# Performance work log

Measured on AMD Instinct MI355X. Metric: run time of the kernel, lower is better.

## Reference

```python
import jax, jax.numpy as jnp
from jax import lax

D_MODEL = 2048
BATCH = 4
SEQ = 4096
DEPTH = 2

MEM_LEN = 256
HEAD_DIM = 128
MIX_W = D_MODEL
MEM_HEADS = 4
MEM_W = MEM_HEADS * HEAD_DIM
POOL_W = MIX_W - MEM_W
POOL_WINDOWS = (2, 4, 8, 16)
POOL_GROUPS = len(POOL_WINDOWS)
POOL_GC = POOL_W // POOL_GROUPS
NSA_W = MIX_W - MEM_W
NSA_HEADS = NSA_W // HEAD_DIM
NSA_KV_HEADS = 4
NSA_GROUP = NSA_HEADS // NSA_KV_HEADS
NSA_KV_W = NSA_KV_HEADS * HEAD_DIM
CMP_LEN = 32
CMP_STRIDE = 16
CMP_HID = 256
SEL_LEN = 64
SEL_TOPK = 16
WINDOW = 512
Q_CHUNK = 32
ROT_DIM = HEAD_DIM // 4
ROPE_THETA = 500000.0
NORM_EPS = 1e-6
FORCE_SCORE = 1e4
NEG_INF = -1e30


def rmsnorm(x, g):
    xf = x.astype(jnp.float32)
    y = xf * lax.rsqrt(jnp.mean(xf * xf, axis=-1, keepdims=True) + NORM_EPS)
    return (y * g.astype(jnp.float32)).astype(x.dtype)


def rope(x, pos):
    half = ROT_DIM // 2
    inv = ROPE_THETA ** (-jnp.arange(half, dtype=jnp.float32) * 2.0 / ROT_DIM)
    ang = pos.astype(jnp.float32)[..., None] * inv
    cos = jnp.cos(ang)[:, :, None, :]
    sin = jnp.sin(ang)[:, :, None, :]
    xr = x[..., :ROT_DIM].astype(jnp.float32)
    x1, x2 = xr[..., :half], xr[..., half:]
    rot = jnp.concatenate([x1 * cos - x2 * sin, x2 * cos + x1 * sin], axis=-1)
    return jnp.concatenate([rot.astype(x.dtype), x[..., ROT_DIM:]], axis=-1)


def masked_softmax(s, mask):
    s = jnp.where(mask, s.astype(jnp.float32), NEG_INF)
    p = jax.nn.softmax(s, axis=-1)
    return jnp.where(mask, p, 0.0)


def memory_attention(q, mem, mem_g, w_mem_kv):
    b, m, _ = mem.shape
    mn = rmsnorm(mem, mem_g)
    kv = (mn @ w_mem_kv).reshape(b, m, 2, MEM_HEADS, HEAD_DIM)
    k, v = kv[:, :, 0], kv[:, :, 1]
    s = jnp.einsum('bshd,bmhd->bhsm', q, k).astype(jnp.float32)
    p = jax.nn.softmax(s, axis=-1).astype(v.dtype)
    o = jnp.einsum('bhsm,bmhd->bshd', p, v)
    return o.reshape(q.shape[0], q.shape[1], MEM_W)


def multiscale_pool(u, w_pool, scale):
    b, s, _ = u.shape
    ug = u.reshape(b, s, POOL_GROUPS, POOL_GC)
    t1 = jnp.arange(1, s + 1, dtype=jnp.float32)[None, :, None]
    outs = []
    for gi, win in enumerate(POOL_WINDOWS):
        v = ug[:, :, gi].astype(jnp.float32)
        c = jnp.cumsum(v, axis=1)
        c_lag = jnp.pad(c, ((0, 0), (win, 0), (0, 0)))[:, :s]
        outs.append((c - c_lag) / jnp.minimum(t1, float(win)) - v)
    pooled = jnp.stack(outs, axis=2).astype(u.dtype)
    mixed = jnp.einsum('bsgc,gcd->bsgd', pooled, w_pool).reshape(b, s, POOL_W)
    return mixed * scale


def nsa_shared_kv(h, kv_norm_g, w_kv, cmp_pe, cmp_w1, cmp_w2, positions):
    b, s, _ = h.shape
    hn = rmsnorm(h, kv_norm_g)
    kv = (hn @ w_kv).reshape(b, s, 6, NSA_KV_HEADS, HEAD_DIM)
    k_c, v_c, k_s, v_s, k_w, v_w = [kv[:, :, i] for i in range(6)]
    k_s = rope(k_s, positions)
    k_w = rope(k_w, positions)
    n_cmp = (s - CMP_LEN) // CMP_STRIDE + 1
    blk = jnp.arange(n_cmp)[:, None] * CMP_STRIDE + jnp.arange(CMP_LEN)[None, :]

    def compress(z, pe, w1, w2):
        zb = z[:, blk] + pe[None, None, :, None, :]
        zb = zb.transpose(0, 1, 3, 2, 4).reshape(b, n_cmp, NSA_KV_HEADS, CMP_LEN * HEAD_DIM)
        return jax.nn.silu(zb @ w1) @ w2

    k_cmp = compress(k_c, cmp_pe[0], cmp_w1[0], cmp_w2[0])
    v_cmp = compress(v_c, cmp_pe[1], cmp_w1[1], cmp_w2[1])
    k_cmp = rope(k_cmp, positions[:, blk[:, -1]])
    n_sel = s // SEL_LEN
    k_blk = k_s.reshape(b, n_sel, SEL_LEN, NSA_KV_HEADS, HEAD_DIM).transpose(0, 3, 1, 2, 4)
    v_blk = v_s.reshape(b, n_sel, SEL_LEN, NSA_KV_HEADS, HEAD_DIM).transpose(0, 3, 1, 2, 4)
    pad = ((0, 0), (WINDOW, 0), (0, 0), (0, 0))
    return (k_cmp, v_cmp, k_blk, v_blk, jnp.pad(k_w, pad), jnp.pad(v_w, pad))


def nsa_attention(q, gates, k_cmp, v_cmp, k_blk, v_blk, k_win, v_win):
    b, s, _, _ = q.shape
    n_cmp = k_cmp.shape[1]
    n_sel = k_blk.shape[2]
    n_top = min(SEL_TOPK, n_sel)
    G, R, L = NSA_KV_HEADS, NSA_GROUP, SEL_LEN
    cmp_start = jnp.arange(n_cmp) * CMP_STRIDE
    cmp_end = cmp_start + CMP_LEN - 1
    sel_start = jnp.arange(n_sel) * SEL_LEN
    ov = (jnp.minimum(cmp_end[:, None], sel_start[None, :] + L - 1)
          - jnp.maximum(cmp_start[:, None], sel_start[None, :]) + 1)
    overlap = jnp.maximum(ov, 0).astype(jnp.float32) / CMP_LEN
    bi = jnp.arange(b)[:, None, None, None]
    gi = jnp.arange(G)[None, :, None, None]
    jsel = jnp.arange(n_sel)

    def chunk(c):
        t0 = c * Q_CHUNK
        t = t0 + jnp.arange(Q_CHUNK)
        qc = lax.dynamic_slice_in_dim(q, t0, Q_CHUNK, axis=1).reshape(b, Q_CHUNK, G, R, HEAD_DIM)
        gc = lax.dynamic_slice_in_dim(gates, t0, Q_CHUNK, axis=1).reshape(b, Q_CHUNK, G, R, 3)
        sc = jnp.einsum('bqgrd,bngd->bgrqn', qc, k_cmp)
        p_cmp = masked_softmax(sc, cmp_end[None, :] <= t[:, None])
        o_cmp = jnp.einsum('bgrqn,bngd->bqgrd', p_cmp.astype(v_cmp.dtype), v_cmp)
        imp = jnp.einsum('bgrqn,nj->bgqj', p_cmp, overlap)
        cur = t // L
        forced = (jsel[None, :] == 0) | (jsel[None, :] == cur[:, None]) | (jsel[None, :] == cur[:, None] - 1)
        ok = sel_start[None, :] <= t[:, None]
        score = jnp.where(ok, jnp.where(forced, FORCE_SCORE, imp), NEG_INF)
        _, idx = lax.top_k(score, n_top)
        k_sel = k_blk[bi, gi, idx].reshape(b, G, Q_CHUNK, n_top * L, HEAD_DIM)
        v_sel = v_blk[bi, gi, idx].reshape(b, G, Q_CHUNK, n_top * L, HEAD_DIM)
        key_pos = (idx[..., None] * L + jnp.arange(L)).reshape(b, G, 1, Q_CHUNK, n_top * L)
        ss = jnp.einsum('bqgrd,bgqmd->bgrqm', qc, k_sel)
        p_sel = masked_softmax(ss, key_pos <= t[None, None, None, :, None])
        o_sel = jnp.einsum('bgrqm,bgqmd->bqgrd', p_sel.astype(v_sel.dtype), v_sel)
        kw = lax.dynamic_slice_in_dim(k_win, t0, WINDOW + Q_CHUNK, axis=1)
        vw = lax.dynamic_slice_in_dim(v_win, t0, WINDOW + Q_CHUNK, axis=1)
        spos = t0 - WINDOW + jnp.arange(WINDOW + Q_CHUNK)
        dist = t[:, None] - spos[None, :]
        win_ok = (dist >= 0) & (dist < WINDOW) & (spos[None, :] >= 0)
        sw = jnp.einsum('bqgrd,bsgd->bgrqs', qc, kw)
        p_w = masked_softmax(sw, win_ok)
        o_win = jnp.einsum('bgrqs,bsgd->bqgrd', p_w.astype(vw.dtype), vw)
        return gc[..., 0:1] * o_cmp + gc[..., 1:2] * o_sel + gc[..., 2:3] * o_win

    out = lax.map(chunk, jnp.arange(s // Q_CHUNK))
    return jnp.moveaxis(out, 0, 1).reshape(b, s, NSA_W)


def pool_layer(x, mem, norm_g, w_in, w_pool, pool_scale, mem_g, w_mem_kv, w_out):
    b, s, _ = x.shape
    h = rmsnorm(x, norm_g)
    proj = h @ w_in
    u, zu, qm, zm = jnp.split(proj, [POOL_W, 2 * POOL_W, 2 * POOL_W + MEM_W], axis=-1)
    y_pool = multiscale_pool(u, w_pool, pool_scale) * jax.nn.silu(zu)
    qm = qm.reshape(b, s, MEM_HEADS, HEAD_DIM) * (HEAD_DIM ** -0.5)
    y_mem = memory_attention(qm, mem, mem_g, w_mem_kv) * jax.nn.silu(zm)
    return x + jnp.concatenate([y_pool, y_mem], axis=-1) @ w_out


def nsa_layer(x, mem, positions, norm_g, w_in, mem_g, w_mem_kv, w_out, shared):
    b, s, _ = x.shape
    h = rmsnorm(x, norm_g)
    proj = h @ w_in
    o1 = NSA_W
    o2 = o1 + 3 * NSA_HEADS
    o3 = o2 + NSA_W
    o4 = o3 + MEM_W
    q, gl, zq, qm, zm = jnp.split(proj, [o1, o2, o3, o4], axis=-1)
    q = rope(q.reshape(b, s, NSA_HEADS, HEAD_DIM), positions) * (HEAD_DIM ** -0.5)
    gates = jax.nn.sigmoid(gl.reshape(b, s, NSA_HEADS, 3))
    y_nsa = nsa_attention(q, gates, *shared) * jax.nn.silu(zq)
    qm = qm.reshape(b, s, MEM_HEADS, HEAD_DIM) * (HEAD_DIM ** -0.5)
    y_mem = memory_attention(qm, mem, mem_g, w_mem_kv) * jax.nn.silu(zm)
    return x + jnp.concatenate([y_nsa, y_mem], axis=-1) @ w_out


def setup_inputs(seed: int = 0) -> dict:
    key = jax.random.key(seed)
    ks = jax.random.split(key, 20)
    n_a = DEPTH // 2
    n_b = DEPTH - n_a
    f32 = jnp.float32

    def w(k, shape, fan_in):
        return jax.random.normal(k, shape, f32) * (fan_in ** -0.5)

    def gain(k, shape):
        return 1.0 + 0.05 * jax.random.normal(k, shape, f32)

    x = jax.random.normal(ks[0], (BATCH, SEQ, D_MODEL), f32)
    mem = jax.random.normal(ks[1], (BATCH, MEM_LEN, D_MODEL), f32)
    offs = jax.random.randint(ks[2], (BATCH, 1), 0, 1024, dtype=jnp.int32)
    positions = (offs + jnp.arange(SEQ, dtype=jnp.int32)[None, :]).astype(jnp.int32)
    b_in_w = 2 * NSA_W + 3 * NSA_HEADS + 2 * MEM_W
    return {
        "x": x,
        "mem": mem,
        "positions": positions,
        "norm_g": gain(ks[3], (DEPTH, D_MODEL)),
        "mem_norm_g": gain(ks[4], (DEPTH, D_MODEL)),
        "w_mem_kv": w(ks[5], (DEPTH, D_MODEL, 2 * MEM_W), D_MODEL),
        "w_out": w(ks[6], (DEPTH, MIX_W, D_MODEL), MIX_W),
        "a_w_in": w(ks[7], (n_a, D_MODEL, 2 * POOL_W + 2 * MEM_W), D_MODEL),
        "a_w_pool": w(ks[8], (n_a, POOL_GROUPS, POOL_GC, POOL_GC), POOL_GC),
        "a_pool_scale": gain(ks[9], (n_a, POOL_W)),
        "b_w_in": w(ks[10], (n_b, D_MODEL, b_in_w), D_MODEL),
        "kv_norm_g": gain(ks[11], (D_MODEL,)),
        "w_kv": w(ks[12], (D_MODEL, 6 * NSA_KV_W), D_MODEL),
        "cmp_pe": 0.1 * jax.random.normal(ks[13], (2, CMP_LEN, HEAD_DIM), f32),
        "cmp_w1": w(ks[14], (2, CMP_LEN * HEAD_DIM, CMP_HID), CMP_LEN * HEAD_DIM),
        "cmp_w2": w(ks[15], (2, CMP_HID, HEAD_DIM), CMP_HID),
        "final_g": gain(ks[16], (D_MODEL,)),
    }


def reference(x, mem, positions, norm_g, mem_norm_g, w_mem_kv, w_out, a_w_in, a_w_pool,
              a_pool_scale, b_w_in, kv_norm_g, w_kv, cmp_pe, cmp_w1, cmp_w2, final_g):
    n_a = DEPTH // 2
    h = x
    shared = None
    for layer in range(DEPTH):
        if layer < n_a:
            h = pool_layer(h, mem, norm_g[layer], a_w_in[layer], a_w_pool[layer],
                           a_pool_scale[layer], mem_norm_g[layer], w_mem_kv[layer], w_out[layer])
        else:
            if layer == n_a:
                shared = nsa_shared_kv(h, kv_norm_g, w_kv, cmp_pe, cmp_w1, cmp_w2, positions)
            h = nsa_layer(h, mem, positions, norm_g[layer], b_w_in[layer - n_a],
                          mem_norm_g[layer], w_mem_kv[layer], w_out[layer], shared)
    return rmsnorm(h, final_g)
```

## Files before the change

### kernel.hip

```cpp
#include <hip/hip_runtime.h>
#include <hip/hip_cooperative_groups.h>
#include <cstdio>
#include <cstdint>
namespace cg = cooperative_groups;

#define LAS __attribute__((address_space(3)))
typedef unsigned short bf16;
typedef unsigned v4u __attribute__((ext_vector_type(4)));
typedef unsigned v2u __attribute__((ext_vector_type(2)));
typedef float f32x4 __attribute__((ext_vector_type(4)));
typedef float f32x2 __attribute__((ext_vector_type(2)));
typedef float f32x16 __attribute__((ext_vector_type(16)));
typedef short bf16x8 __attribute__((ext_vector_type(8)));
typedef short s16x4 __attribute__((ext_vector_type(4)));

constexpr int NB = 4, SEQ = 4096, DM = 2048, MTOK = NB * SEQ;
constexpr int MEMLEN = 256, HD = 128;
constexpr int POOLW = 1536, MEMW = 512, NSAW = 1536, NHEAD = 12, NKVH = 4;
constexpr int N1 = 4096;
constexpr int NKV = 3072;
constexpr int N4 = 7424;
constexpr int NCMP = 255, CMPHID = 256;
constexpr float EPS = 1e-6f;
constexpr float LOG2E = 1.4426950408889634f;
// ... 889 lines not shown
    { const float* xin = F.fin(IX_X); const float* memin = F.fin(IX_MEM);
      constexpr int NROWS = MTOK + NB * MEMLEN;
      for (int m = gw; m < NROWS; m += 4 * NGW) {
          f32x4 a[8], b[8], c[8], d[8];
          const int m1 = m + NGW, m2 = m + 2 * NGW, m3 = m + 3 * NGW;
#define RSRC(mm) ((mm) < MTOK ? xin + (size_t)(mm) * DM : memin + (size_t)((mm) - MTOK) * DM)
#define RFIN(mm, v) do { if ((mm) < MTOK) rms_finish(v, norm_g, XN + (size_t)(mm) * DM, lane); else rms_finish(v, nullptr, MEMN + (size_t)((mm) - MTOK) * DM, lane); } while (0)
          rms_load(RSRC(m), a, lane);
          if (m1 < NROWS) rms_load(RSRC(m1), b, lane);
          if (m2 < NROWS) rms_load(RSRC(m2), c, lane);
          if (m3 < NROWS) rms_load(RSRC(m3), d, lane);
          RFIN(m, a);
          if (m1 < NROWS) RFIN(m1, b);
          if (m2 < NROWS) RFIN(m2, c);
          if (m3 < NROWS) RFIN(m3, d);
#undef RSRC
#undef RFIN
      } }
    const int gt = F.vcu * NTHREADS + tid, NGT = F.G * NTHREADS; const int* positions = (const int*)F.ptr(IX_POS);
    float* ROPE = WSP(float, WS_ROPE); float* ROPEC = WSP(float, WS_ROPEC);
    {
    for (int i = gt; i < MTOK * 16; i += NGT) { const int tok = i >> 4, fi = i & 15;
        const float ang = (float)positions[tok] * rope_inv(fi); float c, s; sincos_acc(ang, c, s);
        ROPE[tok * 32 + fi] = c; ROPE[tok * 32 + 16 + fi] = s; }
    for (int i = gt; i < NB * 256 * 16; i += NGT) { const int bn = i >> 4, fi = i & 15, b = bn >> 8, n = bn & 255;
        float c = 1.f, s = 0.f;
        if (n < NCMP) { const float ang = (float)positions[b * SEQ + 16 * n + 31] * rope_inv(fi); sincos_acc(ang, c, s); }
        ROPEC[bn * 32 + fi] = c; ROPEC[bn * 32 + 16 + fi] = s; }
    }
    { v4u z = {0u, 0u, 0u, 0u};
      v4u* p = (v4u*)(W4T + (size_t)7204 * DM); for (int i = gt; i < 220 * DM / 8; i += NGT) p[i] = z;
      for (int g = 0; g < 4; ++g) { v4u* q = (v4u*)(WPT + (size_t)g * 512 * 384 + 384 * 384); for (int i = gt; i < 128 * 384 / 8; i += NGT) q[i] = z; }
      v4u* kvp = (v4u*)(WSP(bf16, WS_KVB) + (size_t)MTOK * NKV); for (int i = gt; i < 32 * NKV / 8; i += NGT) kvp[i] = z;
      for (int b = 0; b < NB; ++b) { v4u* k = (v4u*)(WSP(bf16, WS_KCMP) + (size_t)(b * 256 + 255) * 512); v4u* v = (v4u*)(WSP(bf16, WS_VCMP) + (size_t)(b * 256 + 255) * 512);
          for (int i = gt; i < 512 / 8; i += NGT) { k[i] = z; v[i] = z; } } }
    __syncthreads();
    for (int item = F.vcu; item < 64; item += F.G) {
        const int ks = item & 7, kv = (item >> 3) & 1, j = (item >> 4) * 64 + lane; const float* pe = F.fin(IX_CMP_PE) + kv * 4096; const float* w1 = cmp_w1 + (size_t)kv * 4096 * 256;
        float a = 0.f; const int kb = ks * 512 + F.wave * 64;
#pragma unroll 8
        for (int k = kb; k < kb + 64; ++k) a = fmaf(pe[k], w1[(size_t)k * 256 + j], a);
        LAS float* red = (LAS float*)F.lds;
        red[F.wave * 64 + lane] = a; __syncthreads();
        if (F.wave == 0) { float t = 0.f; for (int w = 0; w < 8; ++w) t += red[w * 64 + lane]; WSP(float, WS_CBIAS)[(ks * 2 + kv) * 256 + j] = t; }
        __syncthreads();
    }
}

__device__ __forceinline__ void st_bf4(bf16* p, f32x4 v) { v2u w; w.x = cvtpk(v[0], v[1]); w.y = cvtpk(v[2], v[3]); *(v2u*)p = w; }
__device__ __forceinline__ f32x4 silu4(f32x4 v) { return (f32x4){silu_f(v[0]), silu_f(v[1]), silu_f(v[2]), silu_f(v[3])}; }
__device__ __forceinline__ void p2_pool(Frame& F) {
    unsigned char* ws = F.ptr(IX_WS);
    {
        const float* SL = (const float*)(ws + WS_C + 48 * MiB); bf16* MKV0 = WSP(bf16, WS_MKV);
        const int gt0 = F.vcu * NTHREADS + F.tid(), NGT0 = F.G * NTHREADS;
        for (int i = gt0; i < 1024 * 1024 / 4; i += NGT0) { f32x4 a = *(const f32x4*)(SL + (size_t)i * 4);
#pragma unroll
            for (int z = 1; z < 8; ++z) a += *(const f32x4*)(SL + (size_t)z * 1024 * 1024 + (size_t)i * 4);
            st_bf4(MKV0 + (size_t)i * 4, a); }
    }
    const bf16* PROJ = WSP(bf16, WS_A); bf16* POOLED = WSP(bf16, WS_C);
    const int gt = F.vcu * NTHREADS + F.tid(), NGT = F.G * NTHREADS;
    constexpr int NV = POOLW / 8;
    for (int idx = gt; idx < (MTOK / 32) * NV; idx += NGT) {
        const int vec = idx % NV, chunk = idx / NV, g = vec / 48, win = 2 << g;
        const int row0 = chunk * 32, tb0 = row0 & (SEQ - 1);
        const bf16* up = PROJ + (size_t)row0 * N1 + vec * 8;
        float S[8];
#pragma unroll
        for (int e = 0; e < 8; ++e) S[e] = 0.f;
        for (int i = 1; i < win; ++i) if (tb0 - i >= 0) { const v4u w = *(const v4u*)(up - (size_t)i * N1);
            S[0] += bflo(w.x); S[1] += bfhi(w.x); S[2] += bflo(w.y); S[3] += bfhi(w.y); S[4] += bflo(w.z); S[5] += bfhi(w.z); S[6] += bflo(w.w); S[7] += bfhi(w.w); }
        for (int t = 0; t < 32; ++t) {
            const v4u w = *(const v4u*)(up + (size_t)t * N1);
            float u[8] = {bflo(w.x), bfhi(w.x), bflo(w.y), bfhi(w.y), bflo(w.z), bfhi(w.z), bflo(w.w), bfhi(w.w)};
            const int tb = tb0 + t; const float inv = 1.0f / (float)(tb + 1 < win ? tb + 1 : win);
            float o[8];
#pragma unroll
            for (int e = 0; e < 8; ++e) { S[e] += u[e]; o[e] = S[e] * inv - u[e]; }
            v4u ow; ow.x = pk2(o[0], o[1]); ow.y = pk2(o[2], o[3]); ow.z = pk2(o[4], o[5]); ow.w = pk2(o[6], o[7]);
            *(v4u*)(POOLED + (size_t)(row0 + t) * POOLW + vec * 8) = ow;
            if (tb - win + 1 >= 0) { const v4u x = *(const v4u*)(up + (ptrdiff_t)(t - win + 1) * N1);
                S[0] -= bflo(x.x); S[1] -= bfhi(x.x); S[2] -= bflo(x.y); S[3] -= bfhi(x.y); S[4] -= bflo(x.z); S[5] -= bfhi(x.z); S[6] -= bflo(x.w); S[7] -= bfhi(x.w); }
        }
    }
}

struct SchedLin {
    int nM, nN, nz, G, c, wgm;
    const char* A; const char* B; size_t a_pm, a_z, b_pn, b_z;
    int xM, xN; const char* XA; const char* XB; size_t xa_pm, xb_pn;
    __device__ __forceinline__ bool next(int i, pg8::Unit& u) const {
        const long L = (long)i * G + c; const int per = nM * nN; const long tot = (long)per * nz;
        if (L < tot) { const int z = (int)(L / per); int pm, pn; pg8::tile_swz((int)(L % per), nM, nN, wgm, pm, pn);
            u.pm = pm; u.pn = pn; u.z = z; u.kind = 0; u.a = A + pm * a_pm + z * a_z; u.b = B + pn * b_pn + z * b_z; return true; }
        const long X = L - tot; if (X >= (long)xM * xN) return false;
        u.pm = (int)(X / xN); u.pn = (int)(X % xN); u.z = 0; u.kind = 1; u.a = XA + u.pm * xa_pm; u.b = XB + u.pn * xb_pn; return true;
    }
};
struct SchedCmp {
    int G, c; const char* KV; const char* W;
    __device__ __forceinline__ bool next(int i, pg8::Unit& u) const {
        const int L = i * G + c; if (L >= 256) return false;
        const int pm = L & 15, kv = (L >> 4) & 1, ks = L >> 5, b = pm >> 2, g = pm & 3;
        u.pm = pm; u.pn = 0; u.z = ks * 2 + kv; u.kind = 0;
        u.a = KV + ((size_t)((kv * 4 + b) * 4 + g) * SEQ * 128 + ks * 512) * 2;
        u.b = W + ((size_t)kv * 256 * 4096 + ks * 512) * 2;
        return true;
    }
};

#define EPI_ROWS(ai, m) (u.pm * 256 + (ai) * 128 + wr * 64 + (m) * 16 + fr)
#define EPI_COL(bj, n) ((bj) * 128 + wc * 32 + (n) * 16 + fq * 4)
typedef f32x4 acc_t[2][2][4][2];

#define EPI_C8(bj) (64 * wc + 32 * (bj) + 8 * fq)
__device__ __forceinline__ void st_bf8(bf16* p, f32x4 a, f32x4 b) { v4u w; w.x = cvtpk(a[0], a[1]); w.y = cvtpk(a[2], a[3]); w.z = cvtpk(b[0], b[1]); w.w = cvtpk(b[2], b[3]); *(v4u*)p = w; }
struct Epi1 {
    static constexpr bool PERM = true;
    bf16* proj;
    struct State {};
    __device__ __forceinline__ void begin(acc_t& acc, State&, const pg8::Unit&, int, int, int, int) const {
#pragma unroll
        for (int a = 0; a < 2; ++a)
#pragma unroll
            for (int b = 0; b < 2; ++b)
#pragma unroll
                for (int m = 0; m < 4; ++m)
#pragma unroll
                    for (int n = 0; n < 2; ++n) acc[a][b][m][n] = (f32x4){0.f, 0.f, 0.f, 0.f};
    }
    __device__ __forceinline__ void operator()(const acc_t& acc, State&, const pg8::Unit& u, int wr, int wc, int fr, int fq) const {
        const bool act = (u.pn >= 6 && u.pn < 12) || u.pn >= 14;
#pragma unroll
        for (int ai = 0; ai < 2; ++ai)
#pragma unroll
            for (int m = 0; m < 4; ++m) { bf16* rowp = proj + (size_t)EPI_ROWS(ai, m) * N1 + u.pn * 256;
#pragma unroll
                for (int bj = 0; bj < 2; ++bj) { f32x4 v0 = acc[ai][bj][m][0], v1 = acc[ai][bj][m][1]; if (act) { v0 = silu4(v0); v1 = silu4(v1); } st_bf8(rowp + EPI_C8(bj), v0, v1); } }
    }
};
struct Epi3 {
    static constexpr bool PERM = true;
    const float* scale; const bf16* proj; bf16* y0;
    struct State {};
    __device__ __forceinline__ void begin(acc_t& acc, State&, const pg8::Unit&, int, int, int, int) const {
#pragma unroll
        for (int a = 0; a < 2; ++a)
#pragma unroll
            for (int b = 0; b < 2; ++b)
#pragma unroll
                for (int m = 0; m < 4; ++m)
#pragma unroll
                    for (int n = 0; n < 2; ++n) acc[a][b][m][n] = (f32x4){0.f, 0.f, 0.f, 0.f};
    }
    __device__ __forceinline__ void operator()(const acc_t& acc, State&, const pg8::Unit& u, int wr, int wc, int fr, int fq) const {
        const int g = u.z;
#pragma unroll
        for (int ai = 0; ai < 2; ++ai)
#pragma unroll
            for (int m = 0; m < 4; ++m) { const size_t row = EPI_ROWS(ai, m);
#pragma unroll
                for (int bj = 0; bj < 2; ++bj) { const int d = u.pn * 256 + EPI_C8(bj);
                    if (d < 384) {
                        const f32x4 sc0 = *(const f32x4*)(scale + g * 384 + d), sc1 = *(const f32x4*)(scale + g * 384 + d + 4);
                        const v4u zw = *(const v4u*)(proj + row * N1 + POOLW + g * 384 + d);
                        f32x4 v0 = acc[ai][bj][m][0] * sc0, v1 = acc[ai][bj][m][1] * sc1;
                        v0[0] *= bflo(zw.x); v0[1] *= bfhi(zw.x); v0[2] *= bflo(zw.y); v0[3] *= bfhi(zw.y); v1[0] *= bflo(zw.z); v1[1] *= bfhi(zw.z); v1[2] *= bflo(zw.w); v1[3] *= bfhi(zw.w);
                        st_bf8(y0 + row * DM + g * 384 + d, v0, v1); } }
                asm volatile("" ::: "memory"); }
    }
};
template <bool RES_BF16>
struct EpiRes {
    static constexpr bool PERM = true;
    const void* res; bf16* hb; float* ss;
    struct State {};
    __device__ __forceinline__ void begin(acc_t& acc, State&, const pg8::Unit& u, int wr, int wc, int fr, int fq) const {
#pragma unroll
        for (int ai = 0; ai < 2; ++ai)
#pragma unroll
            for (int m = 0; m < 4; ++m) { const size_t row = EPI_ROWS(ai, m);
#pragma unroll
                for (int bj = 0; bj < 2; ++bj) { const size_t off = row * DM + u.pn * 256 + EPI_C8(bj);
                    if constexpr (RES_BF16) { const v4u w = *(const v4u*)((const bf16*)res + off);
                        acc[ai][bj][m][0] = (f32x4){bflo(w.x), bfhi(w.x), bflo(w.y), bfhi(w.y)}; acc[ai][bj][m][1] = (f32x4){bflo(w.z), bfhi(w.z), bflo(w.w), bfhi(w.w)}; }
                    else { acc[ai][bj][m][0] = __builtin_nontemporal_load((const f32x4*)((const float*)res + off)); acc[ai][bj][m][1] = __builtin_nontemporal_load((const f32x4*)((const float*)res + off + 4)); } } }
    }
    __device__ __forceinline__ void operator()(const acc_t& acc, State&, const pg8::Unit& u, int wr, int wc, int fr, int fq) const {
#pragma unroll
        for (int ai = 0; ai < 2; ++ai)
#pragma unroll
            for (int m = 0; m < 4; ++m) { const size_t row = EPI_ROWS(ai, m); float s = 0.f;
#pragma unroll
                for (int bj = 0; bj < 2; ++bj) { const f32x4 h0 = acc[ai][bj][m][0], h1 = acc[ai][bj][m][1];
                    st_bf8(hb + row * DM + u.pn * 256 + EPI_C8(bj), h0, h1);
                    s += (h0[0] * h0[0] + h0[1] * h0[1]) + (h0[2] * h0[2] + h0[3] * h0[3]) + (h1[0] * h1[0] + h1[1] * h1[1]) + (h1[2] * h1[2] + h1[3] * h1[3]); }
                s += __shfl_xor(s, 16); s += __shfl_xor(s, 32);
                if (fq == 0) ss[row * 32 + u.pn * 4 + wc] = s; }
    }
};
struct Epi5 {
    static constexpr bool PERM = true;
    const float* ss1; const float* rope; bf16 *kv, *q1, *zq, *qm1, *zm1, *mkv; float* gates;
    struct State { float rinv[2][4]; };
    __device__ __forceinline__ void begin(acc_t& acc, State& st, const pg8::Unit& u, int wr, int wc, int fr, int fq) const {
#pragma unroll
        for (int a = 0; a < 2; ++a)
#pragma unroll
            for (int b = 0; b < 2; ++b)
#pragma unroll
                for (int m = 0; m < 4; ++m)
#pragma unroll
                    for (int n = 0; n < 2; ++n) acc[a][b][m][n] = (f32x4){0.f, 0.f, 0.f, 0.f};
        if (u.kind == 0) {
#pragma unroll
            for (int ai = 0; ai < 2; ++ai)
#pragma unroll
                for (int m = 0; m < 4; ++m) { const size_t row = EPI_ROWS(ai, m);
                    const float* sp = ss1 + row * 32 + fq * 8; const f32x4 s0 = *(const f32x4*)sp, s1 = *(const f32x4*)(sp + 4);
                    float s = (s0[0] + s0[1]) + (s0[2] + s0[3]) + (s1[0] + s1[1]) + (s1[2] + s1[3]);
                    s += __shfl_xor(s, 16); s += __shfl_xor(s, 32);
                    st.rinv[ai][m] = 1.0f / sqrtf(s * (1.f / DM) + EPS); }
        }
    }
    __device__ __forceinline__ void operator()(const acc_t& acc, State& st, const pg8::Unit& u, int wr, int wc, int fr, int fq) const {
        if (u.kind == 1) {
#pragma unroll
            for (int ai = 0; ai < 2; ++ai)
#pragma unroll
                for (int m = 0; m < 4; ++m) { bf16* rowp = mkv + (size_t)EPI_ROWS(ai, m) * 1024 + u.pn * 256;
#pragma unroll
                    for (int bj = 0; bj < 2; ++bj) st_bf8(rowp + EPI_C8(bj), acc[ai][bj][m][0], acc[ai][bj][m][1]); }
            return;
        }
        const int pn = u.pn;
        bf16* base; int ld, c0; bool dorope = false, act = false;
        const bool kvt = pn < 12;
        if (kvt) { base = kv; ld = 128; c0 = 0; dorope = ((pn >> 1) == 2) || ((pn >> 1) == 4); }
        else if (pn < 18) { base = q1; ld = NSAW; c0 = (pn - 12) * 256; dorope = true; }
        else if (pn < 24) { base = zq; ld = NSAW; c0 = (pn - 18) * 256; act = true; }
        else if (pn < 26) { base = qm1; ld = MEMW; c0 = (pn - 24) * 256; }
        else if (pn < 28) { base = zm1; ld = MEMW; c0 = (pn - 26) * 256; act = true; }
        else { base = nullptr; ld = 0; c0 = 0; }
        const bool rp = dorope && (wc & 1) == 0;
#pragma unroll
        for (int ai = 0; ai < 2; ++ai)
#pragma unroll
            for (int m = 0; m < 4; ++m) { const size_t row = EPI_ROWS(ai, m);
                const float rinv = st.rinv[ai][m];
                if (pn == 28) {
                    if (wc == 0) {
                        const f32x4 a = acc[ai][0][m][0] * rinv, b = acc[ai][0][m][1] * rinv;
                        *(f32x4*)(gates + row * 36 + 8 * fq) = (f32x4){sigmoid_f(a[0]), sigmoid_f(a[1]), sigmoid_f(a[2]), sigmoid_f(a[3])};
                        *(f32x4*)(gates + row * 36 + 8 * fq + 4) = (f32x4){sigmoid_f(b[0]), sigmoid_f(b[1]), sigmoid_f(b[2]), sigmoid_f(b[3])};
                        if (fq == 0) { const f32x4 c = acc[ai][1][m][0] * rinv; *(f32x4*)(gates + row * 36 + 32) = (f32x4){sigmoid_f(c[0]), sigmoid_f(c[1]), sigmoid_f(c[2]), sigmoid_f(c[3])}; }
                    }
                    continue;
                }
#pragma unroll
                for (int bj = 0; bj < 2; ++bj) {
                    f32x4 v0 = acc[ai][bj][m][0] * rinv, v1 = acc[ai][bj][m][1] * rinv;
                    if (bj == 0 && rp) {
                        const int fi = 8 * (fq & 1);
                        const f32x4 c0v = *(const f32x4*)(rope + row * 32 + fi), c1v = *(const f32x4*)(rope + row * 32 + fi + 4);
                        const f32x4 s0v = *(const f32x4*)(rope + row * 32 + 16 + fi), s1v = *(const f32x4*)(rope + row * 32 + 16 + fi + 4);
                        f32x4 p0, p1;
#pragma unroll
                        for (int j = 0; j < 4; ++j) { p0[j] = __shfl_xor(v0[j], 32); p1[j] = __shfl_xor(v1[j], 32); }
                        if (fq < 2) { v0 = v0 * c0v - p0 * s0v; v1 = v1 * c1v - p1 * s1v; }
                        else { v0 = v0 * c0v + p0 * s0v; v1 = v1 * c1v + p1 * s1v; }
                    }
                    if (act) { v0 = silu4(v0); v1 = silu4(v1); }
                    if (kvt) { const int g = (pn & 1) * 2 + (wc >> 1), d = 64 * (wc & 1) + 32 * bj + 8 * fq; const size_t b = row >> 12, t = row & (SEQ - 1);
                        st_bf8(kv + ((((size_t)(pn >> 1) * 4 + b) * 4 + g) * SEQ + t) * 128 + d, v0, v1); }
                    else st_bf8(base + row * ld + c0 + EPI_C8(bj), v0, v1); } }
    }
};
struct Epi6 {
    static constexpr bool PERM = false;
    float* base; int ld; size_t plane;
    struct State {};
    __device__ __forceinline__ void begin(acc_t& acc, State&, const pg8::Unit&, int, int, int, int) const {
#pragma unroll
        for (int a = 0; a < 2; ++a)
#pragma unroll
            for (int b = 0; b < 2; ++b)
#pragma unroll
                for (int m = 0; m < 4; ++m)
#pragma unroll
                    for (int n = 0; n < 2; ++n) acc[a][b][m][n] = (f32x4){0.f, 0.f, 0.f, 0.f};
    }
    __device__ __forceinline__ void operator()(const acc_t& acc, State&, const pg8::Unit& u, int wr, int wc, int fr, int fq) const {
        float* b0 = base + (size_t)u.z * plane + u.pn * 256;
#pragma unroll
        for (int ai = 0; ai < 2; ++ai)
#pragma unroll
            for (int m = 0; m < 4; ++m) { float* rowp = b0 + (size_t)EPI_ROWS(ai, m) * ld;
#pragma unroll
                for (int bj = 0; bj < 2; ++bj)
#pragma unroll
                    for (int n = 0; n < 2; ++n) *(f32x4*)(rowp + EPI_COL(bj, n)) = acc[ai][bj][m][n]; }
    }
};

__device__ __forceinline__ void p7_cmp2(Frame& F) {
    unsigned char* ws = F.ptr(IX_WS); const float* cmp_w2 = F.fin(IX_CMP_W2); bf16* KCo = WSP(bf16, WS_KCMP); bf16* VCo = WSP(bf16, WS_VCMP);
    const float* HID = WSP(float, WS_B); const float* CB = WSP(float, WS_CBIAS); const float* ROPEC = WSP(float, WS_ROPEC);
    LAS float* hs = (LAS float*)F.lds;
    LAS float* os = hs + 16 * 256;
    const int tid = F.tid();
    for (int unit = F.vcu; unit < 512; unit += F.G) {
        const int kv = unit >> 8, rg = unit & 255, row0 = rg * 16;
        { const int r = tid >> 5, c8 = (tid & 31) * 8; f32x4 a0 = {0.f, 0.f, 0.f, 0.f}, a1 = {0.f, 0.f, 0.f, 0.f};
          for (int ks = 0; ks < 8; ++ks) { const float* cb = CB + (ks * 2 + kv) * 256 + c8; a0 += *(const f32x4*)cb; a1 += *(const f32x4*)(cb + 4); }
          for (int ks = 0; ks < 8; ++ks) { const float* p = HID + ((size_t)(ks * 2 + kv) * 4096 + row0 + r) * 256 + c8; a0 += *(const f32x4*)p; a1 += *(const f32x4*)(p + 4); }
          LAS float* d = hs + r * 256 + c8;
          d[0] = silu_f(a0[0]); d[1] = silu_f(a0[1]); d[2] = silu_f(a0[2]); d[3] = silu_f(a0[3]); d[4] = silu_f(a1[0]); d[5] = silu_f(a1[1]); d[6] = silu_f(a1[2]); d[7] = silu_f(a1[3]); }
        __syncthreads();
        const int r = tid >> 5, dg = tid & 31; const float* w2 = cmp_w2 + (size_t)kv * 256 * 128 + dg * 4;
        f32x4 a = {0.f, 0.f, 0.f, 0.f};
#pragma unroll 8
        for (int j = 0; j < 256; ++j) { const float h = hs[r * 256 + j]; a += *(const f32x4*)(w2 + j * 128) * h; }
        LAS float* od = os + r * 128 + dg * 4; od[0] = a[0]; od[1] = a[1]; od[2] = a[2]; od[3] = a[3];
        __syncthreads();
        const int row = row0 + r, bg = row >> 8, n = row & 255, b = bg >> 2, g = bg & 3;
        if (n < NCMP) {
            float o[4];
#pragma unroll
            for (int e = 0; e < 4; ++e) { const int d = dg * 4 + e; float v = os[r * 128 + d];
                if (kv == 0 && d < 32) { const int fi = d & 15; const float c = ROPEC[(b * 256 + n) * 32 + fi], s = ROPEC[(b * 256 + n) * 32 + 16 + fi];
                    v = d < 16 ? v * c - os[r * 128 + d + 16] * s : v * c + os[r * 128 + d - 16] * s; }
                o[e] = v; }
            bf16* dst = (kv == 0 ? KCo : VCo) + (size_t)(b * 256 + n) * 512 + g * 128 + dg * 4;
            v2u w; w.x = pk2(o[0], o[1]); w.y = pk2(o[2], o[3]); *(v2u*)dst = w;
        }
        __syncthreads();
    }
}

__device__ __forceinline__ void p8_select(Frame& F) {
    using namespace att;
    char* lds = F.ldsg; unsigned char* ws = F.ptr(IX_WS);
    const bf16* KC = WSP(bf16, WS_KCMP); const bf16* Q1 = WSP(bf16, WS_Q1); unsigned long long* SEL = WSP(unsigned long long, WS_SEL);
    const int wid = F.wave;
    for (int unit = F.vcu; unit < NB * NKVH * 16; unit += F.G) {
        const int tid = F.tid(), lane = tid & 63, r32 = lane & 31, hi = lane >> 5;
        const int sr = tid >> 4, sc = (tid & 15) * 8;
        const int qt = unit & 15, g = (unit >> 4) & 3, b = unit >> 6;
#pragma unroll
        for (int tt = 0; tt < 4; ++tt)
#pragma unroll
            for (int hf = 0; hf < 2; ++hf) { const int key = tt * 64 + hf * 32 + sr;
                *(bf16x8*)(lds + tt * SHM_K + KSWZ(hf * 32 + sr, sc * 2)) = load8(KC + (size_t)(b * 256 + key) * 512 + g * 128 + sc); }
        __syncthreads();
        const int t = qt * 256 + wid * 32 + r32, lim = (t - 31) >> 4;
        float imp[32];
#pragma unroll
// ... 131 lines not shown
        for (int q = 0; q < 4; ++q) { const int mm = m + q * NGW < MTOK ? m + q * NGW : m; const v2u* p = (const v2u*)(H2B + (size_t)mm * DM) + lane;
#pragma unroll
            for (int j = 0; j < 8; ++j) a[q][j] = __builtin_nontemporal_load(p + 64 * j);
            rv[q] = lane < 32 ? SS2[(size_t)mm * 32 + lane] : 0.f; }
#pragma unroll
        for (int q = 0; q < 4; ++q) { const int mm = m + q * NGW; if (mm < MTOK) {
            const float rinv = 1.0f / sqrtf(wave_sum(rv[q]) * (1.f / DM) + EPS);
            f32x4* o = (f32x4*)(out + (size_t)mm * DM) + lane;
#pragma unroll
            for (int j = 0; j < 8; ++j) __builtin_nontemporal_store((f32x4){bflo(a[q][j].x), bfhi(a[q][j].x), bflo(a[q][j].y), bfhi(a[q][j].y)} * rinv * g[j], o + 64 * j); } }
    }
}

#ifndef WGM_P1
#define WGM_P1 4
#endif
#ifndef WGM_P3
#define WGM_P3 4
#endif
#ifndef WGM_P4
#define WGM_P4 2
#endif
#ifndef WGM_P5
#define WGM_P5 2
#endif
#ifndef WGM_P10
#define WGM_P10 2
#endif
__global__ void __launch_bounds__(NTHREADS, 2) fwd_kernel(Args args) {
    extern __shared__ __attribute__((aligned(16))) unsigned char lds[];
    Frame F;
    F.lds = (LAS unsigned char*)lds; F.ldsg = (char*)lds;
    F.wave = __builtin_amdgcn_readfirstlane((int)threadIdx.x >> 6);
    F.G = gridDim.x; { const int bx = blockIdx.x; F.vcu = (F.G % 8 == 0) ? (bx % 8) * (F.G / 8) + bx / 8 : bx; }
    if (threadIdx.x < 19) { const unsigned long long v = threadIdx.x < 17 ? (unsigned long long)args.in[threadIdx.x < 17 ? threadIdx.x : 0] : (threadIdx.x == 17 ? (unsigned long long)args.out : (unsigned long long)args.ws);
        ((LAS unsigned long long*)(F.lds + TAB_OFF))[threadIdx.x] = v; }
    if (threadIdx.x == 32) { ((LAS unsigned*)(F.lds + MISC_OFF))[0] = 0u; ((LAS unsigned*)(F.lds + MISC_OFF))[1] = 0u; }
    if (!MK_PER_PHASE && threadIdx.x == 0) (void)xb_add((unsigned*)(args.ws + WS_CTL) + 1024 + XB_XCNT(xb_xcc_id()), 1u);
    __syncthreads();
    const int lo = args.ph_lo, hi = args.ph_hi;
#ifndef PH_MASK
#define PH_MASK 0xfff
#endif
#define IN(k) (((PH_MASK >> (k)) & 1) && lo <= (k) && (k) < hi)
#ifndef REPEAT_MASK
#define REPEAT_MASK 0
#endif
#define REPS(k) (1 + ((REPEAT_MASK >> (k)) & 1))
#define GBAR() xcd_barrier((unsigned*)(F.ptr(IX_WS) + WS_CTL) + 1024, (volatile LAS unsigned*)(F.lds + MISC_OFF), (unsigned)F.G, F.tid())
#define SEAM(k) do { if (IN(k) && IN((k) + 1)) xcd_barrier((unsigned*)(F.ptr(IX_WS) + WS_CTL) + 1024, (volatile LAS unsigned*)(F.lds + MISC_OFF), (unsigned)F.G, F.tid()); } while (0)
    const size_t TILE_B = (size_t)256 * DM * 2;

    if (IN(0)) for (int rep = 0; rep < REPS(0); ++rep) { if (rep) GBAR(); p0_prologue(F); } SEAM(0);

    if (IN(1)) for (int rep = 0; rep < REPS(1); ++rep) { if (rep) GBAR(); unsigned char* ws = F.ptr(IX_WS);
        pg8::Geo g{DM, DM, DM / 64, 256};
        SchedLin S{64, 16, 1, F.G, (int)blockIdx.x, WGM_P1, (const char*)WSP(bf16, WS_B), (const char*)WSP(bf16, WS_W1T), TILE_B, 0, TILE_B, 0, 0, 0, nullptr, nullptr, 0, 0};
        Epi1 E{WSP(bf16, WS_A)};
        pg8::gemm_phase<Epi1, SchedLin, true, true>(F.lds, F.tid(), g, S, E);
        {
            pg8::Geo g2{DM, DM, 4, 256};
            SchedLin S2{4, 4, 8, F.G, (int)blockIdx.x, 4, (const char*)WSP(bf16, WS_MEMN), (const char*)WSP(bf16, WS_WMT), TILE_B, (size_t)256 * 2, TILE_B, (size_t)256 * 2, 0, 0, nullptr, nullptr, 0, 0};
            Epi6 E2{(float*)(ws + WS_C + 48 * MiB), 1024, (size_t)1024 * 1024};
            pg8::gemm_phase<Epi6, SchedLin, true, true>(F.lds, F.tid(), g2, S2, E2);
        }
    } SEAM(1);

#ifdef DUPBAR
    for (int i = 0; i < 10; ++i) GBAR();
#endif
    if (IN(2)) for (int rep = 0; rep < REPS(2); ++rep) { if (rep) GBAR(); p2_pool(F); } SEAM(2);

    if (IN(3)) for (int rep = 0; rep < REPS(3); ++rep) { if (rep) GBAR(); unsigned char* ws = F.ptr(IX_WS);
        pg8::Geo g{POOLW, 384, 6, 256};
        SchedLin S{64, 2, 4, F.G, (int)blockIdx.x, WGM_P3, (const char*)WSP(bf16, WS_C), (const char*)WSP(bf16, WS_WPT), (size_t)256 * POOLW * 2, (size_t)384 * 2, (size_t)256 * 384 * 2, (size_t)512 * 384 * 2,
                   0, 0, nullptr, nullptr, 0, 0};
        Epi3 E{F.fin(IX_A_POOL_SCALE), WSP(bf16, WS_A), WSP(bf16, WS_B)};
        pg8::gemm_phase<Epi3, SchedLin, true, true>(F.lds, F.tid(), g, S, E);
#ifdef DUP3G
        GBAR(); pg8::gemm_phase<Epi3, SchedLin, true, true>(F.lds, F.tid(), g, S, E);
#endif
        AttnCtx C{}; C.QM = WSP(bf16, WS_A); C.qm_ld = N1; C.qm_c0 = 2 * POOLW; C.ZM = WSP(bf16, WS_A); C.zm_ld = N1; C.zm_c0 = 2 * POOLW + MEMW;
        C.MKV = WSP(bf16, WS_MKV); C.Y = WSP(bf16, WS_B);
#ifndef NO_ATT3
        attn_run_mem(F, C, NB * 4 * 16);
#ifdef DUP3A
        GBAR(); attn_run_mem(F, C, NB * 4 * 16);
#endif
#endif
    } SEAM(3);

    if (IN(4)) for (int rep = 0; rep < REPS(4); ++rep) { if (rep) GBAR(); unsigned char* ws = F.ptr(IX_WS);
        pg8::Geo g{DM, DM, DM / 64, 256};
        SchedLin S{64, 8, 1, F.G, (int)blockIdx.x, WGM_P4, (const char*)WSP(bf16, WS_B), (const char*)WSP(bf16, WS_WO0T), TILE_B, 0, TILE_B, 0, 0, 0, nullptr, nullptr, 0, 0};
        bf16* h1b = (bf16*)F.ptr(IX_OUT);
        EpiRes<false> E{F.fin(IX_X), h1b, WSP(float, WS_SS1)};
        pg8::gemm_phase<EpiRes<false>, SchedLin, true, true>(F.lds, F.tid(), g, S, E);
    } SEAM(4);

    if (IN(5)) for (int rep = 0; rep < REPS(5); ++rep) { if (rep) GBAR(); unsigned char* ws = F.ptr(IX_WS);
        pg8::Geo g{DM, DM, DM / 64, 256};
        SchedLin S{64, 29, 1, F.G, (int)blockIdx.x, WGM_P5, (const char*)F.ptr(IX_OUT), (const char*)WSP(bf16, WS_W4T), TILE_B, 0, TILE_B, 0,
                   4, 4, (const char*)WSP(bf16, WS_MEMN), (const char*)(WSP(bf16, WS_WMT) + (size_t)1024 * DM), TILE_B, TILE_B};
        Epi5 E{WSP(float, WS_SS1), WSP(float, WS_ROPE), WSP(bf16, WS_KVB), WSP(bf16, WS_Q1), WSP(bf16, WS_ZQ), WSP(bf16, WS_QM1), WSP(bf16, WS_ZM1), WSP(bf16, WS_MKV) + (size_t)1024 * 1024, WSP(float, WS_GATES)};
        pg8::gemm_phase<Epi5, SchedLin, true, true>(F.lds, F.tid(), g, S, E);
    } SEAM(5);

    if (IN(6)) for (int rep = 0; rep < REPS(6); ++rep) { if (rep) GBAR(); unsigned char* ws = F.ptr(IX_WS);
        pg8::Geo g{16 * 128, 4096, 8, 256};
        SchedCmp S{F.G, (int)blockIdx.x, (const char*)WSP(bf16, WS_KVB), (const char*)WSP(bf16, WS_WC1T)};
        Epi6 E{WSP(float, WS_B), 256, (size_t)4096 * 256};
        pg8::gemm_phase<Epi6, SchedCmp, true, true>(F.lds, F.tid(), g, S, E);
    } SEAM(6);

    if (IN(7)) for (int rep = 0; rep < REPS(7); ++rep) { if (rep) GBAR(); p7_cmp2(F); } SEAM(7);

    if (IN(8)) for (int rep = 0; rep < REPS(8); ++rep) { if (rep) GBAR(); p8_select(F); }
#ifdef DUP8
    GBAR(); p8_select(F);
#endif
    SEAM(8);

    if (IN(9)) for (int rep = 0; rep < REPS(9); ++rep) { if (rep) GBAR(); unsigned char* ws = F.ptr(IX_WS);
        AttnCtx C{}; C.KV = WSP(bf16, WS_KVB); C.KC = WSP(bf16, WS_KCMP); C.VC = WSP(bf16, WS_VCMP); C.Q1 = WSP(bf16, WS_Q1); C.ZQ = WSP(bf16, WS_ZQ);
        C.QM = WSP(bf16, WS_QM1); C.qm_ld = MEMW; C.qm_c0 = 0; C.ZM = WSP(bf16, WS_ZM1); C.zm_ld = MEMW; C.zm_c0 = 0; C.MKV = WSP(bf16, WS_MKV) + (size_t)1024 * 1024;
        C.gates = WSP(float, WS_GATES); C.SEL = WSP(unsigned long long, WS_SEL); C.YACC = WSP(float, WS_C); C.Y = WSP(bf16, WS_B);
        attn_run(F, C, NB * NHEAD * 16, NB * 4 * 16);
    } SEAM(9);

    if (IN(10)) for (int rep = 0; rep < REPS(10); ++rep) { if (rep) GBAR(); unsigned char* ws = F.ptr(IX_WS);
        pg8::Geo g{DM, DM, DM / 64, 256};
        SchedLin S{64, 8, 1, F.G, (int)blockIdx.x, WGM_P10, (const char*)WSP(bf16, WS_B), (const char*)WSP(bf16, WS_WO1T), TILE_B, 0, TILE_B, 0, 0, 0, nullptr, nullptr, 0, 0};
        EpiRes<true> E{F.ptr(IX_OUT), WSP(bf16, WS_C), WSP(float, WS_SS2)};
        pg8::gemm_phase<EpiRes<true>, SchedLin, true, true>(F.lds, F.tid(), g, S, E);
    } SEAM(10);

    if (IN(11)) for (int rep = 0; rep < REPS(11); ++rep) { if (rep) GBAR(); p11_final(F); }
#undef IN
#undef SEAM
}

extern "C" void kernel_launch(void* const* d_in, const int* in_sizes, int n_in, void* d_out, int out_size, void* d_ws, size_t ws_size, hipStream_t stream) {
    static int grid = 0;
    if (grid == 0) {
        if (n_in != 17 || in_sizes[0] != MTOK * DM || out_size != MTOK * DM || ws_size < WS_END) {
            fprintf(stderr, "kernel_launch: unexpected shapes (n_in %d, in0 %d, out %d, ws %zu < %zu)\n", n_in, n_in > 0 ? in_sizes[0] : -1, out_size, ws_size, (size_t)WS_END); grid = -1; return; }
        int dev = 0, cus = 0, per_cu = 0;
        if (hipGetDevice(&dev) != hipSuccess || hipDeviceGetAttribute(&cus, hipDeviceAttributeMultiprocessorCount, dev) != hipSuccess) { fprintf(stderr, "kernel_launch: device query failed\n"); grid = -1; return; }
        if (hipFuncSetAttribute((const void*)fwd_kernel, hipFuncAttributeMaxDynamicSharedMemorySize, LDS_BYTES) != hipSuccess) { fprintf(stderr, "kernel_launch: hipFuncSetAttribute failed\n"); grid = -1; return; }
        if (hipOccupancyMaxActiveBlocksPerMultiprocessor(&per_cu, (const void*)fwd_kernel, NTHREADS, LDS_BYTES) != hipSuccess || per_cu < 1) {
            fprintf(stderr, "kernel_launch: occupancy query says %d blocks per CU\n", per_cu); (void)hipGetLastError(); per_cu = 1; }
        grid = cus * (per_cu > 1 ? 1 : per_cu);
    }
    if (grid < 0) return;
    (void)hipMemsetAsync((char*)d_ws + WS_CTL, 0, 65536, stream);
    Args a{};
    for (int i = 0; i < 17; ++i) a.in[i] = d_in[i];
    a.out = (float*)d_out; a.ws = (unsigned char*)d_ws;
#if MK_PER_PHASE
    for (int p = 0; p < NPHASE; ++p) { a.ph_lo = p; a.ph_hi = p + 1; hipLaunchKernelGGL(fwd_kernel, dim3(grid), dim3(NTHREADS), LDS_BYTES, stream, a); }
#else
    a.ph_lo = 0; a.ph_hi = NPHASE;
    void* kargs[] = {&a};
    hipError_t e = hipLaunchCooperativeKernel((const void*)fwd_kernel, dim3(grid), dim3(NTHREADS), kargs, LDS_BYTES, stream);
    if (e != hipSuccess) fprintf(stderr, "kernel_launch: cooperative launch failed: %s (grid %d)\n", hipGetErrorString(e), grid);
// ... 3 lines not shown
```

Before: 1.722 ms.

## Split-K the layer-1 memory K/V and gate GEMMs out of phase 5

The layer-1 memory K/V projection moves out of the phase-5 GEMM and into the phase-1 split-K memory GEMM, which now covers both layers through a dedicated scheduler, with the slab reduction in the pool phase handling both layers. The thin 36-column gate-logit tile is likewise pulled from phase 5 into its own 4-way split-K GEMM whose partial sums are reduced, normalised and passed through sigmoid in a new pass after phase 6. The aim is to shorten the tail of phase 5 by removing the underused gate tile and the mixed-kind units, and to spread that work across more workgroups. The cost is extra fp32 slab traffic and an added elementwise reduction pass.

```diff
diff --git a/kernel.hip b/kernel.hip
--- a/kernel.hip
+++ b/kernel.hip
@@ -965,11 +965,11 @@
 __device__ __forceinline__ void p2_pool(Frame& F) {
     unsigned char* ws = F.ptr(IX_WS);
     {
-        const float* SL = (const float*)(ws + WS_C + 48 * MiB); bf16* MKV0 = WSP(bf16, WS_MKV);
+        const float* SL = (const float*)(ws + WS_D); bf16* MKV0 = WSP(bf16, WS_MKV);
         const int gt0 = F.vcu * NTHREADS + F.tid(), NGT0 = F.G * NTHREADS;
-        for (int i = gt0; i < 1024 * 1024 / 4; i += NGT0) { f32x4 a = *(const f32x4*)(SL + (size_t)i * 4);
-#pragma unroll
-            for (int z = 1; z < 8; ++z) a += *(const f32x4*)(SL + (size_t)z * 1024 * 1024 + (size_t)i * 4);
+        for (int i = gt0; i < 2 * 1024 * 1024 / 4; i += NGT0) { const float* s0 = SL + (size_t)(i >> 18) * 8 * 1024 * 1024 + (size_t)(i & 262143) * 4; f32x4 a = *(const f32x4*)s0;
+#pragma unroll
+            for (int z = 1; z < 8; ++z) a += *(const f32x4*)(s0 + (size_t)z * 1024 * 1024);
             st_bf4(MKV0 + (size_t)i * 4, a); }
     }
     const bf16* PROJ = WSP(bf16, WS_A); bf16* POOLED = WSP(bf16, WS_C);
@@ -1023,6 +1023,29 @@
     }
 };
 
+struct SchedMem {
+    int G, c; const char* A; const char* B;
+    __device__ __forceinline__ bool next(int i, pg8::Unit& u) const {
+        const int L = i * G + c; if (L >= 256) return false;
+        const int pm = L & 3, pn = (L >> 2) & 3, ks = (L >> 4) & 7, layer = L >> 7;
+        u.pm = pm; u.pn = pn; u.z = layer * 8 + ks; u.kind = 0;
+        u.a = A + (size_t)pm * 256 * DM * 2 + ks * 512;
+        u.b = B + ((size_t)layer * 1024 + pn * 256) * DM * 2 + ks * 512;
+        return true;
+    }
+};
+struct SchedGate {
+    int G, c; const char* A; const char* B;
+    __device__ __forceinline__ bool next(int i, pg8::Unit& u) const {
+        const int L = i * G + c; if (L >= 256) return false;
+        const int pm = L >> 2, ks = L & 3;
+        u.pm = pm; u.pn = 0; u.z = ks; u.kind = 0;
+        u.a = A + (size_t)pm * 256 * DM * 2 + ks * 1024;
+        u.b = B + ks * 1024;
+        return true;
+    }
+};
+
 #define EPI_ROWS(ai, m) (u.pm * 256 + (ai) * 128 + wr * 64 + (m) * 16 + fr)
 #define EPI_COL(bj, n) ((bj) * 128 + wc * 32 + (n) * 16 + fq * 4)
 typedef f32x4 acc_t[2][2][4][2];
@@ -1115,7 +1138,7 @@
 };
 struct Epi5 {
     static constexpr bool PERM = true;
-    const float* ss1; const float* rope; bf16 *kv, *q1, *zq, *qm1, *zm1, *mkv; float* gates;
+    const float* ss1; const float* rope; bf16 *kv, *q1, *zq, *qm1, *zm1;
     struct State { float rinv[2][4]; };
     __device__ __forceinline__ void begin(acc_t& acc, State& st, const pg8::Unit& u, int wr, int wc, int fr, int fq) const {
 #pragma unroll
@@ -1126,7 +1149,7 @@
                 for (int m = 0; m < 4; ++m)
 #pragma unroll
                     for (int n = 0; n < 2; ++n) acc[a][b][m][n] = (f32x4){0.f, 0.f, 0.f, 0.f};
-        if (u.kind == 0) {
+        {
 #pragma unroll
             for (int ai = 0; ai < 2; ++ai)
 #pragma unroll
@@ -1138,15 +1161,6 @@
         }
     }
     __device__ __forceinline__ void operator()(const acc_t& acc, State& st, const pg8::Unit& u, int wr, int wc, int fr, int fq) const {
-        if (u.kind == 1) {
-#pragma unroll
-            for (int ai = 0; ai < 2; ++ai)
-#pragma unroll
-                for (int m = 0; m < 4; ++m) { bf16* rowp = mkv + (size_t)EPI_ROWS(ai, m) * 1024 + u.pn * 256;
-#pragma unroll
-                    for (int bj = 0; bj < 2; ++bj) st_bf8(rowp + EPI_C8(bj), acc[ai][bj][m][0], acc[ai][bj][m][1]); }
-            return;
-        }
         const int pn = u.pn;
         bf16* base; int ld, c0; bool dorope = false, act = false;
         const bool kvt = pn < 12;
@@ -1154,23 +1168,13 @@
         else if (pn < 18) { base = q1; ld = NSAW; c0 = (pn - 12) * 256; dorope = true; }
         else if (pn < 24) { base = zq; ld = NSAW; c0 = (pn - 18) * 256; act = true; }
         else if (pn < 26) { base = qm1; ld = MEMW; c0 = (pn - 24) * 256; }
-        else if (pn < 28) { base = zm1; ld = MEMW; c0 = (pn - 26) * 256; act = true; }
-        else { base = nullptr; ld = 0; c0 = 0; }
+        else { base = zm1; ld = MEMW; c0 = (pn - 26) * 256; act = true; }
         const bool rp = dorope && (wc & 1) == 0;
 #pragma unroll
         for (int ai = 0; ai < 2; ++ai)
 #pragma unroll
             for (int m = 0; m < 4; ++m) { const size_t row = EPI_ROWS(ai, m);
                 const float rinv = st.rinv[ai][m];
-                if (pn == 28) {
-                    if (wc == 0) {
-                        const f32x4 a = acc[ai][0][m][0] * rinv, b = acc[ai][0][m][1] * rinv;
-                        *(f32x4*)(gates + row * 36 + 8 * fq) = (f32x4){sigmoid_f(a[0]), sigmoid_f(a[1]), sigmoid_f(a[2]), sigmoid_f(a[3])};
-                        *(f32x4*)(gates + row * 36 + 8 * fq + 4) = (f32x4){sigmoid_f(b[0]), sigmoid_f(b[1]), sigmoid_f(b[2]), sigmoid_f(b[3])};
-                        if (fq == 0) { const f32x4 c = acc[ai][1][m][0] * rinv; *(f32x4*)(gates + row * 36 + 32) = (f32x4){sigmoid_f(c[0]), sigmoid_f(c[1]), sigmoid_f(c[2]), sigmoid_f(c[3])}; }
-                    }
-                    continue;
-                }
 #pragma unroll
                 for (int bj = 0; bj < 2; ++bj) {
                     f32x4 v0 = acc[ai][bj][m][0] * rinv, v1 = acc[ai][bj][m][1] * rinv;
@@ -1216,7 +1220,46 @@
                     for (int n = 0; n < 2; ++n) *(f32x4*)(rowp + EPI_COL(bj, n)) = acc[ai][bj][m][n]; }
     }
 };
-
+struct EpiG {
+    static constexpr bool PERM = true;
+    float* slab;
+    struct State {};
+    __device__ __forceinline__ void begin(acc_t& acc, State&, const pg8::Unit&, int, int, int, int) const {
+#pragma unroll
+        for (int a = 0; a < 2; ++a)
+#pragma unroll
+            for (int b = 0; b < 2; ++b)
+#pragma unroll
+                for (int m = 0; m < 4; ++m)
+#pragma unroll
+                    for (int n = 0; n < 2; ++n) acc[a][b][m][n] = (f32x4){0.f, 0.f, 0.f, 0.f};
+    }
+    __device__ __forceinline__ void operator()(const acc_t& acc, State&, const pg8::Unit& u, int wr, int wc, int fr, int fq) const {
+        if (wc != 0) return;
+        float* b0 = slab + (size_t)u.z * MTOK * 36;
+#pragma unroll
+        for (int ai = 0; ai < 2; ++ai)
+#pragma unroll
+            for (int m = 0; m < 4; ++m) { float* rowp = b0 + (size_t)EPI_ROWS(ai, m) * 36;
+                *(f32x4*)(rowp + 8 * fq) = acc[ai][0][m][0]; *(f32x4*)(rowp + 8 * fq + 4) = acc[ai][0][m][1];
+                if (fq == 0) *(f32x4*)(rowp + 32) = acc[ai][1][m][0]; }
+    }
+};
+
+__device__ __forceinline__ void gates_finish(Frame& F) {
+    unsigned char* ws = F.ptr(IX_WS); const float* SL = WSP(float, WS_C); const float* SS1 = WSP(float, WS_SS1); float* GATES = WSP(float, WS_GATES);
+    const int gt = F.vcu * NTHREADS + F.tid(), NGT = F.G * NTHREADS;
+    for (int i = gt; i < MTOK * 9; i += NGT) { const int row = i / 9, c4 = (i - row * 9) * 4;
+        f32x4 s = {0.f, 0.f, 0.f, 0.f};
+#pragma unroll
+        for (int q = 0; q < 8; ++q) s += *(const f32x4*)(SS1 + (size_t)row * 32 + q * 4);
+        const float rinv = 1.0f / sqrtf(((s[0] + s[1]) + (s[2] + s[3])) * (1.f / DM) + EPS);
+        f32x4 a = *(const f32x4*)(SL + (size_t)row * 36 + c4);
+#pragma unroll
+        for (int z = 1; z < 4; ++z) a += *(const f32x4*)(SL + (size_t)z * MTOK * 36 + (size_t)row * 36 + c4);
+        a = a * rinv;
+        *(f32x4*)(GATES + (size_t)row * 36 + c4) = (f32x4){sigmoid_f(a[0]), sigmoid_f(a[1]), sigmoid_f(a[2]), sigmoid_f(a[3])}; }
+}
 __device__ __forceinline__ void p7_cmp2(Frame& F) {
     unsigned char* ws = F.ptr(IX_WS); const float* cmp_w2 = F.fin(IX_CMP_W2); bf16* KCo = WSP(bf16, WS_KCMP); bf16* VCo = WSP(bf16, WS_VCMP);
     const float* HID = WSP(float, WS_B); const float* CB = WSP(float, WS_CBIAS); const float* ROPEC = WSP(float, WS_ROPEC);
@@ -1454,6 +1497,9 @@
     const size_t TILE_B = (size_t)256 * DM * 2;
 
     if (IN(0)) for (int rep = 0; rep < REPS(0); ++rep) { if (rep) GBAR(); p0_prologue(F); } SEAM(0);
+#ifdef DUP0
+    GBAR(); p0_prologue(F); GBAR();
+#endif
 
     if (IN(1)) for (int rep = 0; rep < REPS(1); ++rep) { if (rep) GBAR(); unsigned char* ws = F.ptr(IX_WS);
         pg8::Geo g{DM, DM, DM / 64, 256};
@@ -1462,9 +1508,9 @@
         pg8::gemm_phase<Epi1, SchedLin, true, true>(F.lds, F.tid(), g, S, E);
         {
             pg8::Geo g2{DM, DM, 4, 256};
-            SchedLin S2{4, 4, 8, F.G, (int)blockIdx.x, 4, (const char*)WSP(bf16, WS_MEMN), (const char*)WSP(bf16, WS_WMT), TILE_B, (size_t)256 * 2, TILE_B, (size_t)256 * 2, 0, 0, nullptr, nullptr, 0, 0};
-            Epi6 E2{(float*)(ws + WS_C + 48 * MiB), 1024, (size_t)1024 * 1024};
-            pg8::gemm_phase<Epi6, SchedLin, true, true>(F.lds, F.tid(), g2, S2, E2);
+            SchedMem S2{F.G, (int)blockIdx.x, (const char*)WSP(bf16, WS_MEMN), (const char*)WSP(bf16, WS_WMT)};
+            Epi6 E2{(float*)(ws + WS_D), 1024, (size_t)1024 * 1024};
+            pg8::gemm_phase<Epi6, SchedMem, true, true>(F.lds, F.tid(), g2, S2, E2);
         }
     } SEAM(1);
 
@@ -1502,10 +1548,15 @@
 
     if (IN(5)) for (int rep = 0; rep < REPS(5); ++rep) { if (rep) GBAR(); unsigned char* ws = F.ptr(IX_WS);
         pg8::Geo g{DM, DM, DM / 64, 256};
-        SchedLin S{64, 29, 1, F.G, (int)blockIdx.x, WGM_P5, (const char*)F.ptr(IX_OUT), (const char*)WSP(bf16, WS_W4T), TILE_B, 0, TILE_B, 0,
-                   4, 4, (const char*)WSP(bf16, WS_MEMN), (const char*)(WSP(bf16, WS_WMT) + (size_t)1024 * DM), TILE_B, TILE_B};
-        Epi5 E{WSP(float, WS_SS1), WSP(float, WS_ROPE), WSP(bf16, WS_KVB), WSP(bf16, WS_Q1), WSP(bf16, WS_ZQ), WSP(bf16, WS_QM1), WSP(bf16, WS_ZM1), WSP(bf16, WS_MKV) + (size_t)1024 * 1024, WSP(float, WS_GATES)};
+        SchedLin S{64, 28, 1, F.G, (int)blockIdx.x, WGM_P5, (const char*)F.ptr(IX_OUT), (const char*)WSP(bf16, WS_W4T), TILE_B, 0, TILE_B, 0, 0, 0, nullptr, nullptr, 0, 0};
+        Epi5 E{WSP(float, WS_SS1), WSP(float, WS_ROPE), WSP(bf16, WS_KVB), WSP(bf16, WS_Q1), WSP(bf16, WS_ZQ), WSP(bf16, WS_QM1), WSP(bf16, WS_ZM1)};
         pg8::gemm_phase<Epi5, SchedLin, true, true>(F.lds, F.tid(), g, S, E);
+        {
+            pg8::Geo g2{DM, DM, 8, 256};
+            SchedGate S2{F.G, (int)blockIdx.x, (const char*)F.ptr(IX_OUT), (const char*)(WSP(bf16, WS_W4T) + (size_t)28 * 256 * DM)};
+            EpiG E2{WSP(float, WS_C)};
+            pg8::gemm_phase<EpiG, SchedGate, true, true>(F.lds, F.tid(), g2, S2, E2);
+        }
     } SEAM(5);
 
     if (IN(6)) for (int rep = 0; rep < REPS(6); ++rep) { if (rep) GBAR(); unsigned char* ws = F.ptr(IX_WS);
@@ -1513,6 +1564,7 @@
         SchedCmp S{F.G, (int)blockIdx.x, (const char*)WSP(bf16, WS_KVB), (const char*)WSP(bf16, WS_WC1T)};
         Epi6 E{WSP(float, WS_B), 256, (size_t)4096 * 256};
         pg8::gemm_phase<Epi6, SchedCmp, true, true>(F.lds, F.tid(), g, S, E);
+        gates_finish(F);
     } SEAM(6);
 
     if (IN(7)) for (int rep = 0; rep < REPS(7); ++rep) { if (rep) GBAR(); p7_cmp2(F); } SEAM(7);
```

Measured after the change: 1.703 ms. About the same (-1.1%).
